# Kernel optimization log

Hardware: AMD Instinct MI355X
Metric: run time of the kernel (lower is better)

Reference implementation:

```python
import math
import jax
import jax.numpy as jnp
from jax import lax
import numpy as np

D_MODEL = 1024
BATCH = 8
SEQ = 2048
DEPTH = 2

HEAD_DIM = 64
N_HEADS = D_MODEL // HEAD_DIM
N_MIXERS = 4
GROUP_HEADS = N_HEADS // N_MIXERS
GROUP_WIDTH = GROUP_HEADS * HEAD_DIM
D_FF = 4 * D_MODEL
NORM_EPS = 1e-6
Q_BLOCK = 128
NEG_INF = -1e30
FORCE = 1e30
TINY = 1e-30
N_BUCKETS = 32
MAX_DISTANCE = 128
N_BIAS_HEADS = 3 * GROUP_HEADS
MOBA_BLOCK = 256
MOBA_TOPK = 3
MOBA_Q_CHUNK = 64
NSA_KV_DIM = HEAD_DIM
CMP_LEN = 32
CMP_STRIDE = 16
CMP_HIDDEN = 256
SLC_LEN = 64
SLC_TOPN = 4
WINDOW = 512
DIFF_HALF = HEAD_DIM // 2
SPLIT_SIZES = ((GROUP_WIDTH,) * 3
               + (GROUP_WIDTH,) * 3
               + (GROUP_WIDTH,)
               + (NSA_KV_DIM,) * 6
               + (3 * GROUP_HEADS,)
               + (GROUP_WIDTH,) * 3)
D_IN = sum(SPLIT_SIZES)


def _rmsnorm(x, g):
    xf = x.astype(jnp.float32)
    y = xf * lax.rsqrt(jnp.mean(xf * xf, axis=-1, keepdims=True) + NORM_EPS)
    return (y * g.astype(jnp.float32)).astype(x.dtype)


def _masked_softmax(logits, mask):
    s = jnp.where(mask, logits, NEG_INF)
    m = jnp.max(s, axis=-1, keepdims=True)
    e = jnp.where(mask, jnp.exp(s - m), 0.0)
    return e / jnp.maximum(jnp.sum(e, axis=-1, keepdims=True), TINY)


def _t5_bucket(dist):
    n = jnp.maximum(dist, 0)
    max_exact = N_BUCKETS // 2
    nf = jnp.maximum(n, 1).astype(jnp.float32)
    large = max_exact + (jnp.log(nf / max_exact) / math.log(MAX_DISTANCE / max_exact)
                         * (N_BUCKETS - max_exact)).astype(jnp.int32)
    large = jnp.minimum(large, N_BUCKETS - 1)
    return jnp.where(n < max_exact, n, large)


def _rel_bias(dist, table):
    return jnp.moveaxis(table[_t5_bucket(dist)], -1, 0).astype(jnp.float32)


def _rel_bias_per_head(dist, table):
    h = table.shape[1]
    h_idx = jnp.arange(h).reshape((1, h) + (1,) * (dist.ndim - 2))
    return table.T[h_idx, _t5_bucket(dist)].astype(jnp.float32)


def _heads(t, n_heads):
    b, s, _ = t.shape
    return t.reshape(b, s, n_heads, -1).transpose(0, 2, 1, 3)


def _merge_heads(t):
    b, h, s, d = t.shape
    return t.transpose(0, 2, 1, 3).reshape(b, s, h * d)


def _q_blocks(t, block):
    b, h, s = t.shape[:3]
    t = t.reshape((b, h, s // block, block) + t.shape[3:])
    return jnp.moveaxis(t, 2, 0)


def _unblock(t):
    t = jnp.moveaxis(t, 0, 2)
    b, h, n, blk = t.shape[:4]
    return t.reshape((b, h, n * blk) + t.shape[4:])


def stick_breaking_attention(q, k, v):
    b, h, s, d = q.shape
    scale = d ** -0.5
    kpos = jnp.arange(s)

    def one_block(args):
        qb, i = args
        qpos = i * Q_BLOCK + jnp.arange(Q_BLOCK)
        z = jnp.einsum('bhqd,bhkd->bhqk', qb, k).astype(jnp.float32) * scale
        mask = kpos[None, :] < qpos[:, None]
        log_keep = jnp.where(mask, -jax.nn.softplus(z), 0.0)
        suffix = lax.cumsum(log_keep, axis=3, reverse=True) - log_keep
        a = jnp.where(mask, jnp.exp(jax.nn.log_sigmoid(z) + suffix), 0.0)
        return jnp.einsum('bhqk,bhkd->bhqd', a.astype(v.dtype), v)

    out = lax.map(one_block, (_q_blocks(q, Q_BLOCK), jnp.arange(s // Q_BLOCK)))
    return _unblock(out)


def moba_attention(q, k, v, table):
    b, h, s, d = q.shape
    scale = d ** -0.5
    n_blk = -(-s // MOBA_BLOCK)
    pad = n_blk * MOBA_BLOCK - s
    k_blk = jnp.pad(k, ((0, 0), (0, 0), (0, pad), (0, 0))).reshape(b, h, n_blk, MOBA_BLOCK, d)
    v_blk = jnp.pad(v, ((0, 0), (0, 0), (0, pad), (0, 0))).reshape(b, h, n_blk, MOBA_BLOCK, d)
    k_mean = jnp.mean(k_blk.astype(jnp.float32), axis=3)
    n_sel = min(MOBA_TOPK, n_blk - 1)
    blk_ids = jnp.arange(n_blk)
    in_blk = jnp.arange(MOBA_BLOCK)
    b_idx = jnp.arange(b)[:, None, None, None]
    h_idx = jnp.arange(h)[None, :, None, None]

    def one_chunk(args):
        qc, i = args
        qpos = i * MOBA_Q_CHUNK + jnp.arange(MOBA_Q_CHUNK)
        own = (i * MOBA_Q_CHUNK) // MOBA_BLOCK
        k_own = lax.dynamic_index_in_dim(k_blk, own, axis=2, keepdims=False)
        v_own = lax.dynamic_index_in_dim(v_blk, own, axis=2, keepdims=False)
        dist_own = qpos[:, None] - (own * MOBA_BLOCK + in_blk)[None, :]
        s_own = (jnp.einsum('bhqd,bhkd->bhqk', qc, k_own).astype(jnp.float32) * scale
                 + _rel_bias(dist_own, table)[None])
        m_own = jnp.broadcast_to(dist_own >= 0, s_own.shape)
        if n_sel == 0:
            p = _masked_softmax(s_own, m_own)
            return jnp.einsum('bhqk,bhkd->bhqd', p.astype(v.dtype), v_own)
        gate = jnp.einsum('bhqd,bhnd->bhqn', qc.astype(jnp.float32), k_mean)
        gate = jnp.where(blk_ids < own, gate, NEG_INF)
        _, sel = lax.top_k(gate, n_sel)
        k_sel = k_blk[b_idx, h_idx, sel]
        v_sel = v_blk[b_idx, h_idx, sel]
        sel_pos = sel[..., None] * MOBA_BLOCK + in_blk
        dist_sel = qpos[:, None, None] - sel_pos
        s_sel = (jnp.einsum('bhqd,bhqnkd->bhqnk', qc, k_sel).astype(jnp.float32) * scale
                 + _rel_bias_per_head(dist_sel, table))
        m_sel = jnp.broadcast_to((sel < own)[..., None], s_sel.shape)
        n_flat = n_sel * MOBA_BLOCK
        s_all = jnp.concatenate([s_sel.reshape(b, h, MOBA_Q_CHUNK, n_flat), s_own], axis=-1)
        m_all = jnp.concatenate([m_sel.reshape(b, h, MOBA_Q_CHUNK, n_flat), m_own], axis=-1)
        p = _masked_softmax(s_all, m_all)
        p_sel = p[..., :n_flat].reshape(s_sel.shape)
        p_own = p[..., n_flat:]
        return (jnp.einsum('bhqnk,bhqnkd->bhqd', p_sel.astype(v.dtype), v_sel)
                + jnp.einsum('bhqk,bhkd->bhqd', p_own.astype(v.dtype), v_own))

    out = lax.map(one_chunk, (_q_blocks(q, MOBA_Q_CHUNK), jnp.arange(s // MOBA_Q_CHUNK)))
    return _unblock(out)


def nsa_attention(q, k_c, v_c, k_s, v_s, k_w, v_w, gates, pos_k, pos_v, wk1, wk2, wv1, wv2, table):
    b, h, s, d = q.shape
    scale = d ** -0.5
    tpos = jnp.arange(s)
    n_cmp = (s - CMP_LEN) // CMP_STRIDE + 1
    cmp_idx = np.arange(n_cmp)[:, None] * CMP_STRIDE + np.arange(CMP_LEN)[None, :]
    cmp_end = jnp.asarray(cmp_idx[:, -1])

    def compress(t, pos, w1, w2):
        blocks = t[:, cmp_idx] + pos
        return jax.nn.gelu(blocks.reshape(b, n_cmp, CMP_LEN * d) @ w1) @ w2

    kc = compress(k_c, pos_k, wk1, wk2)
    vc = compress(v_c, pos_v, wv1, wv2)
    dist_c = tpos[:, None] - cmp_end[None, :]
    s_c = (jnp.einsum('bhtd,bcd->bhtc', q, kc).astype(jnp.float32) * scale
           + _rel_bias(dist_c, table)[None])
    p_c = _masked_softmax(s_c, dist_c >= 0)
    o_cmp = jnp.einsum('bhtc,bcd->bhtd', p_c.astype(vc.dtype), vc)
    n_slc = s // SLC_LEN
    n_top = min(SLC_TOPN, n_slc)
    s_start = np.arange(n_slc) * SLC_LEN
    cover = np.clip(np.minimum(cmp_idx[:, -1][:, None], (s_start + SLC_LEN - 1)[None, :])
                    - np.maximum(cmp_idx[:, 0][:, None], s_start[None, :]) + 1, 0, None) / CMP_LEN
    importance = jnp.einsum('btc,cj->btj', jnp.sum(p_c, axis=1), jnp.asarray(cover, jnp.float32))
    own = tpos // SLC_LEN
    blk = jnp.arange(n_slc)
    imp = jnp.where(blk[None, :] == own[:, None], FORCE,
                    jnp.where(blk[None, :] < own[:, None], importance, NEG_INF))
    _, sel = lax.top_k(imp, n_top)
    n_qb = s // Q_BLOCK
    sel_b = sel.reshape(b, n_qb, Q_BLOCK, n_top).transpose(1, 0, 2, 3)
    ks_blk = k_s.reshape(b, n_slc, SLC_LEN, d)
    vs_blk = v_s.reshape(b, n_slc, SLC_LEN, d)
    kw_pad = jnp.pad(k_w, ((0, 0), (WINDOW, 0), (0, 0)))
    vw_pad = jnp.pad(v_w, ((0, 0), (WINDOW, 0), (0, 0)))
    b_idx = jnp.arange(b)[:, None, None]
    in_slc = jnp.arange(SLC_LEN)
    in_win = jnp.arange(WINDOW + Q_BLOCK)

    def one_block(args):
        qb, selc, i = args
        qpos = i * Q_BLOCK + jnp.arange(Q_BLOCK)
        k_sel = ks_blk[b_idx, selc]
        v_sel = vs_blk[b_idx, selc]
        dist_s = qpos[:, None, None] - (selc[..., None] * SLC_LEN + in_slc)
        s_s = (jnp.einsum('bhqd,bqnkd->bhqnk', qb, k_sel).astype(jnp.float32) * scale
               + jnp.moveaxis(table[_t5_bucket(dist_s)], -1, 1).astype(jnp.float32))
        m_s = jnp.broadcast_to((dist_s >= 0)[:, None], s_s.shape)
        flat = (b, h, Q_BLOCK, n_top * SLC_LEN)
        p_s = _masked_softmax(s_s.reshape(flat), m_s.reshape(flat)).reshape(s_s.shape)
        o_s = jnp.einsum('bhqnk,bqnkd->bhqd', p_s.astype(v_sel.dtype), v_sel)
        kw = lax.dynamic_slice_in_dim(kw_pad, i * Q_BLOCK, WINDOW + Q_BLOCK, axis=1)
        vw = lax.dynamic_slice_in_dim(vw_pad, i * Q_BLOCK, WINDOW + Q_BLOCK, axis=1)
        kpos = i * Q_BLOCK - WINDOW + in_win
        dist_w = qpos[:, None] - kpos[None, :]
        m_w = (dist_w >= 0) & (dist_w < WINDOW) & (kpos[None, :] >= 0)
        s_w = (jnp.einsum('bhqd,bkd->bhqk', qb, kw).astype(jnp.float32) * scale
               + _rel_bias(dist_w, table)[None])
        p_w = _masked_softmax(s_w, m_w)
        o_w = jnp.einsum('bhqk,bkd->bhqd', p_w.astype(vw.dtype), vw)
        return o_s, o_w

    o_slc, o_win = lax.map(one_block, (_q_blocks(q, Q_BLOCK), sel_b, jnp.arange(n_qb)))
    o_slc, o_win = _unblock(o_slc), _unblock(o_win)
    g = jax.nn.sigmoid(gates.astype(jnp.float32)).reshape(b, s, 3, h).transpose(2, 0, 3, 1)[..., None]
    g = g.astype(q.dtype)
    return g[0] * o_cmp + g[1] * o_slc + g[2] * o_win


def diff_attention(q, k, v, lam, table):
    s = q.shape[2]
    scale = q.shape[-1] ** -0.5
    kpos = jnp.arange(s)

    def one_block(args):
        qb, i = args
        qpos = i * Q_BLOCK + jnp.arange(Q_BLOCK)
        dist = qpos[:, None] - kpos[None, :]
        sc = (jnp.einsum('bhqcd,bhkcd->bhcqk', qb, k).astype(jnp.float32) * scale
              + _rel_bias(dist, table)[None, :, None])
        p = _masked_softmax(sc, dist >= 0)
        w = p[:, :, 0] - lam * p[:, :, 1]
        return jnp.einsum('bhqk,bhkd->bhqd', w.astype(v.dtype), v)

    out = lax.map(one_block, (_q_blocks(q, Q_BLOCK), jnp.arange(s // Q_BLOCK)))
# ... rest of the reference not shown
```

## Files before the change

### kernel.hip

```cpp
#include <hip/hip_runtime.h>
#include <hip/hip_cooperative_groups.h>
#include <cstdio>
#include <cstdint>
namespace cg = cooperative_groups;

namespace pg8 {
#define PG8_LAS __attribute__((address_space(3)))
typedef unsigned short bf16_t;
typedef short bf16x8 __attribute__((ext_vector_type(8)));
typedef float f32x4 __attribute__((ext_vector_type(4)));
typedef unsigned u32x4 __attribute__((ext_vector_type(4)));
constexpr int BM = 256, BK = 64, HALF = 128, HTB = HALF * BK * 2  , STAGE_BYTES = 8 * HTB, NXCD = 8, WGM = 8;

__host__ __device__ __forceinline__ int lds_byte(int r, int c) { const int st = (r >> 4) * 2 + (c >> 5), rr = r & 15, cc = c & 31, ob = rr * 64 + cc * 2; return st * 1024 + (ob ^ (((ob >> 9) & 1) << 5)); }
__host__ __device__ __forceinline__ void stage_rc(int b, int& R, int& C) { const int st = b / 1024, sb = b % 1024, swz = sb ^ (((sb >> 9) & 1) << 5); R = (st >> 1) * 16 + swz / 64; C = (st & 1) * 32 + (swz % 64) / 2; }
__host__ __device__ __forceinline__ int perm32(int rho) { const int n = rho >> 4, i = rho & 15; return 8 * (i >> 2) + 4 * n + (i & 3); }

struct Unit { int pm, pn; };
struct Gemm { const bf16_t* A; const bf16_t* Bt; int M, N, K; };

struct StaticOrder {
    int nM, nN, nwg, G, c;
    __host__ __device__ void init(int M, int N, int G_, int c_) { nM = M / BM; nN = N / BM; nwg = nM * nN; G = G_; c = c_; }
    __host__ __device__ bool next(int i, Unit& u) const {
// ... 561 lines not shown
            for (int db = 0; db < 2; ++db) { const s16x4 l = lo[2 * s2 + db], h = hh[2 * s2 + db];
                const bf16x8 vf = {l[0], l[1], l[2], l[3], h[0], h[1], h[2], h[3]};
                o[db] = MFMA32(vf, pk[2 * half + s2], o[db]); }
    }
}
__device__ __forceinline__ void osm(f32x16& p0, f32x16& p1, float& m, float& l, f32x16 (&o)[2]) {
    float mx = fmaxf(p0[0], p1[0]);
#pragma unroll
    for (int i = 1; i < 16; ++i) mx = fmaxf(mx, fmaxf(p0[i], p1[i]));
    mx = fmaxf(mx, xhalf(mx));
    const float mn = fmaxf(m, mx);
    if (__any(mn > m)) { const float al = __builtin_amdgcn_exp2f(m - mn); l *= al;
#pragma unroll
        for (int i = 0; i < 16; ++i) { o[0][i] *= al; o[1][i] *= al; }
        m = mn; }
    float s = 0.f;
#pragma unroll
    for (int i = 0; i < 16; ++i) { p0[i] = __builtin_amdgcn_exp2f(p0[i] - m); p1[i] = __builtin_amdgcn_exp2f(p1[i] - m); s += p0[i] + p1[i]; }
    l += s;
}
template <bool CAUSAL> __device__ __forceinline__ void bias_mask(f32x16& p0, f32x16& p1, float c2, const LAS float* b2e, int tq, int s0, int hi, bool near, bool diag) {
    if (!near) { const float bc = b2e[64 + 127];
#pragma unroll
        for (int i = 0; i < 16; ++i) { p0[i] = fmaf(p0[i], c2, bc); p1[i] = fmaf(p1[i], c2, bc); }
    } else {
        const int rel = tq - s0 - 4 * hi;
        const LAS float* bp = b2e + (rel + 64 - 63);
#pragma unroll
        for (int i = 0; i < 16; ++i) { const int k0 = (i & 3) + 8 * (i >> 2);
            p0[i] = fmaf(p0[i], c2, bp[63 - k0]); p1[i] = fmaf(p1[i], c2, bp[63 - k0 - 32]); }
        if (CAUSAL && diag) {
#pragma unroll
            for (int i = 0; i < 16; ++i) { const int k0 = (i & 3) + 8 * (i >> 2);
                if (rel < k0) p0[i] = -INFINITY; if (rel < k0 + 32) p1[i] = -INFINITY; } }
    }
}

constexpr float SM_THR = 8.0f;
__device__ __forceinline__ float max32(const f32x16& p0, const f32x16& p1) {
    float a = fmaxf(fmaxf(p0[0], p0[1]), p1[0]), b = fmaxf(fmaxf(p0[2], p0[3]), p1[1]); a = fmaxf(fmaxf(a, p1[2]), p1[3]);
#pragma unroll
    for (int r = 4; r < 16; r += 4) { a = fmaxf(fmaxf(a, p0[r]), p0[r + 1]); b = fmaxf(fmaxf(b, p0[r + 2]), p0[r + 3]); a = fmaxf(fmaxf(a, p1[r]), p1[r + 1]); b = fmaxf(fmaxf(b, p1[r + 2]), p1[r + 3]); }
    return fmaxf(a, b);
}
template <bool LANEMASK, bool LOWER> __device__ __forceinline__ void soft(f32x16& p0, f32x16& p1, float c2, const LAS float* b2e, int rel, bool near, bool diag, bool mine, bool low, int r1,
                                                                          float& m, float& l, f32x16 (&o)[2]) {
    const float bc = b2e[64 + 127];
    if (near) {
        const LAS float* bp = b2e + 12 * BEXT + (rel + 64 - 63);
#pragma unroll
        for (int i = 0; i < 16; ++i) { const int k0 = (i & 3) + 8 * (i >> 2); p0[i] += bp[63 - k0]; p1[i] += bp[63 - k0 - 32]; }
        if (diag) {
#pragma unroll
            for (int i = 0; i < 16; ++i) { const int k0 = (i & 3) + 8 * (i >> 2); if (rel < k0) p0[i] = -INFINITY; if (rel < k0 + 32) p1[i] = -INFINITY; } }
    }
    if (LOWER && low) {
#pragma unroll
        for (int i = 0; i < 16; ++i) { const int k0 = (i & 3) + 8 * (i >> 2); if (k0 < r1) p0[i] = -INFINITY; if (k0 + 32 < r1) p1[i] = -INFINITY; } }
    float tm = max32(p0, p1); tm = fmaxf(tm, xhalf(tm)); tm = fmaf(tm, c2, bc);
    if (LANEMASK && !mine) tm = -INFINITY;
    const float mn = tm > m + SM_THR ? tm : m, al = __builtin_amdgcn_exp2f(m - mn);
    m = mn; l *= al;
#pragma unroll
    for (int i = 0; i < 16; ++i) { o[0][i] *= al; o[1][i] *= al; }
    float off = bc - m; if (LANEMASK && !mine) off = -INFINITY;
    float s = 0.f;
#pragma unroll
    for (int i = 0; i < 16; ++i) { p0[i] = __builtin_amdgcn_exp2f(fmaf(p0[i], c2, off)); p1[i] = __builtin_amdgcn_exp2f(fmaf(p1[i], c2, off)); s += p0[i] + p1[i]; }
    l += s;
}
template <int D0, int ND> __device__ __forceinline__ void qk_issue(f32x16& p0, f32x16& p1, const LAS unsigned char* kb, const bf16x8 (&q)[4], int lane) {
#pragma unroll
    for (int i = 0; i < 16; ++i) { p0[i] = 0.f; p1[i] = 0.f; }
    qk<D0, ND>(p0, p1, kb, q, lane);
}
#define SOFT_PV(LM, LW, P0, P1, VB, O, M, L, NEAR, DIAG, MINE, LOW, R1) do { soft<LM, LW>(P0, P1, c2, b2, tq - s0_ - 4 * hi, NEAR, DIAG, MINE, LOW, R1, M, L, O); \
    bf16x8 pk_[4] = {pack8(P0, 0), pack8(P0, 1), pack8(P1, 0), pack8(P1, 1)}; pv(O, VB, pk_, lane); } while (0)

template <int D0, int ND, bool LM> __device__ __forceinline__ void causal_pass(const bf16_t* kbase, const bf16_t* vbase, LAS unsigned char* lds, const bf16x8 (&q)[4], float c2, const LAS float* b2,
        int tq, int tq0, int hi, int lane, int wave, int nt, int own, unsigned sel, float& m, float& l, f32x16 (&o)[2]) {
#pragma unroll
    for (int k = 0; k < 4; ++k) if (k < nt) dma_tile(kbase, vbase, 64 * k, lds, k, wave, lane);
    END_STEP(-1, nt);
    f32x16 sc0, sc1;
    int sl = 0, sl4 = 4;
    for (int j = 0; j < nt; ++j) {
        const LAS unsigned char* vb = lds + sl * SLOT_B + SLOT_V; const int sn = sl == NSLOT - 1 ? 0 : sl + 1;
        if (j + 4 < nt) dma_tile(kbase, vbase, 64 * (j + 4), lds, sl4, wave, lane);
        for (int rep = 0; rep < 2; ++rep) {
          qk_issue<D0, ND>(sc0, sc1, lds + sl * SLOT_B, q, lane); __builtin_amdgcn_sched_barrier(0);
          const int s0_ = 64 * j, nb = j >> 2; const bool mine = nb >= own || ((sel >> nb) & 1u);
          SOFT_PV(LM, false, sc0, sc1, vb, o, m, l, (tq0 - (s0_ + 63)) < 113, (s0_ + 63) > tq0, mine, false, 0); __builtin_amdgcn_sched_barrier(0); }
        END_STEP(j, nt);
        sl = sn; sl4 = sl4 == NSLOT - 1 ? 0 : sl4 + 1; }
}

__device__ __forceinline__ void diff_unit(const bf16_t* proj, const float* subln, float lam, float post, bf16_t* mixed, LAS unsigned char* lds, int b, int h, int qb) {
    const int tid = opq_tid(), lane = tid & 63, wave = __builtin_amdgcn_readfirstlane(tid >> 6), hi = lane >> 5;
    const int tq0 = qb * 256 + wave * 32, tq = tq0 + (lane & 31);
    const bf16_t* kbase = proj + (size_t)b * SEQ * LDP + C_DFK + h * 64; const bf16_t* vbase = proj + (size_t)b * SEQ * LDP + C_DFV + h * 64;
    const LAS float* b2 = (const LAS float*)(lds + L_BIAS) + (8 + h) * BEXT;
    bf16x8 q[4];
    { const bf16_t* qrow = proj + ((size_t)b * SEQ + tq) * LDP + C_DFQ + h * 64 + hi * 8;
#pragma unroll
      for (int d0 = 0; d0 < 4; ++d0) q[d0] = *(const bf16x8*)(qrow + d0 * 16); }
    const float c2 = 0.17677669529663687f * LOG2E;
    float m1 = -1e30f, m2 = -1e30f, l1 = 0.f, l2 = 0.f; f32x16 o1[2], o2[2];
#pragma unroll
    for (int i = 0; i < 16; ++i) { o1[0][i] = 0.f; o1[1][i] = 0.f; o2[0][i] = 0.f; o2[1][i] = 0.f; }
    causal_pass<0, 2, false>(kbase, vbase, lds, q, c2, b2, tq, tq0, hi, lane, wave, 4 * (qb + 1), 0, 0u, m1, l1, o1);
    l1 += xhalf(l1);
    { const float r1 = 1.0f / fmaxf(l1, TINY);
#pragma unroll
      for (int i = 0; i < 16; ++i) { o1[0][i] *= r1; o1[1][i] *= r1; } }
    causal_pass<2, 2, false>(kbase, vbase, lds, q, c2, b2, tq, tq0, hi, lane, wave, 4 * (qb + 1), 0, 0u, m2, l2, o2);
    l2 += xhalf(l2);
    const float r1 = 1.0f, r2 = lam / fmaxf(l2, TINY);
    float ss = 0.f;
#pragma unroll
    for (int db = 0; db < 2; ++db)
#pragma unroll
        for (int i = 0; i < 16; ++i) { const float v = o1[db][i] * r1 - o2[db][i] * r2; o1[db][i] = v; ss = fmaf(v, v, ss); }
    ss += xhalf(ss);
    const float rs = post / sqrtf(ss * (1.0f / 64.0f) + 1e-6f);
    bf16_t* orow = mixed + ((size_t)b * SEQ + tq) * DM + 768 + h * 64;
#pragma unroll
    for (int db = 0; db < 2; ++db)
#pragma unroll
        for (int g = 0; g < 4; ++g) { const int d = 32 * db + 8 * g + 4 * hi; const f32x4 gn = *(const f32x4*)(subln + d);
            uint2 w; w.x = pk2(o1[db][4 * g] * rs * gn[0], o1[db][4 * g + 1] * rs * gn[1]); w.y = pk2(o1[db][4 * g + 2] * rs * gn[2], o1[db][4 * g + 3] * rs * gn[3]);
            *(uint2*)(orow + d) = w; }
}

__device__ __forceinline__ void store_ot(bf16_t* orow, const f32x16 (&o)[2], float sc, int hi) {
#pragma unroll
    for (int db = 0; db < 2; ++db)
#pragma unroll
        for (int g = 0; g < 4; ++g) { uint2 w; w.x = pk2(o[db][4 * g] * sc, o[db][4 * g + 1] * sc); w.y = pk2(o[db][4 * g + 2] * sc, o[db][4 * g + 3] * sc);
            *(uint2*)(orow + 32 * db + 8 * g + 4 * hi) = w; }
}

__device__ __forceinline__ void moba_unit(const bf16_t* proj, const float* kmean, bf16_t* mixed, LAS unsigned char* lds, int b, int h, int own) {
    const int tid = opq_tid(), lane = tid & 63, wave = __builtin_amdgcn_readfirstlane(tid >> 6), hi = lane >> 5;
    const int tq0 = own * 256 + wave * 32, tq = tq0 + (lane & 31);
    const bf16_t* kbase = proj + (size_t)b * SEQ * LDP + C_MBK + h * 64; const bf16_t* vbase = proj + (size_t)b * SEQ * LDP + C_MBV + h * 64;
    const LAS float* b2 = (const LAS float*)(lds + L_BIAS) + (0 + h) * BEXT;
    bf16x8 q[4];
    { const bf16_t* qrow = proj + ((size_t)b * SEQ + tq) * LDP + C_MBQ + h * 64 + hi * 8;
#pragma unroll
      for (int d0 = 0; d0 < 4; ++d0) q[d0] = *(const bf16x8*)(qrow + d0 * 16); }
    unsigned sel = 0u;
    { float g[7];
#pragma unroll
      for (int n = 0; n < 7; ++n) { float a = 0.f;
          if (n < own) { const float* km = kmean + ((size_t)(b * 4 + h) * 8 + n) * 64 + hi * 8;
#pragma unroll
              for (int d0 = 0; d0 < 4; ++d0) { const f32x4 k0 = *(const f32x4*)(km + d0 * 16), k1 = *(const f32x4*)(km + d0 * 16 + 4); const u32x4 qw = __builtin_bit_cast(u32x4, q[d0]);
                  a = fmaf(bflo(qw.x), k0[0], a); a = fmaf(bfhi(qw.x), k0[1], a); a = fmaf(bflo(qw.y), k0[2], a); a = fmaf(bfhi(qw.y), k0[3], a);
                  a = fmaf(bflo(qw.z), k1[0], a); a = fmaf(bfhi(qw.z), k1[1], a); a = fmaf(bflo(qw.w), k1[2], a); a = fmaf(bfhi(qw.w), k1[3], a); } }
          g[n] = a + xhalf(a); }
#pragma unroll
      for (int r = 0; r < 3; ++r) { int best = -1; float bv = -3.0e38f;
#pragma unroll
          for (int n = 0; n < 7; ++n) if (n < own && !((sel >> n) & 1u) && g[n] > bv) { bv = g[n]; best = n; }
          if (best >= 0) sel |= 1u << best; } }
    const float c2 = 0.125f * LOG2E;
    float m = -1e30f, l = 0.f; f32x16 o[2];
#pragma unroll
    for (int i = 0; i < 16; ++i) { o[0][i] = 0.f; o[1][i] = 0.f; }
    causal_pass<0, 4, true>(kbase, vbase, lds, q, c2, b2, tq, tq0, hi, lane, wave, 4 * (own + 1), own, sel, m, l, o);
    l += xhalf(l);
    store_ot(mixed + ((size_t)b * SEQ + tq) * DM + 256 + h * 64, o, 1.0f / fmaxf(l, TINY), hi);
}

constexpr int L_IMP = L_MISC, L_WM = L_IMP + 4 * 64 * 33 * 4, L_NSA_END = L_WM + 64;
__device__ __forceinline__ void nsa_unit(const bf16_t* proj, const bf16_t* kc, const bf16_t* vc, bf16_t* mixed, LAS unsigned char* lds, int b, int own) {
    const int tid = opq_tid(), lane = tid & 63, wave = __builtin_amdgcn_readfirstlane(tid >> 6), hi = lane >> 5, hd = wave >> 1, qs = wave & 1;
// ... 226 lines not shown
    const int n = item & 7, bh = item >> 3, b = bh >> 2, h = bh & 3, d = tid & 63, part = tid >> 6;
    const bf16_t* kb = proj + ((size_t)b * SEQ + n * 256 + part * 32) * LDP + C_MBK + h * 64 + d;
    float a = 0.f;
    for (int i = 0; i < 32; ++i) a += __uint_as_float((unsigned)kb[(size_t)i * LDP] << 16);
    scr[part * 64 + d] = a;
    __syncthreads();
    if (tid < 64) { float s = 0.f;
#pragma unroll
        for (int p = 0; p < 8; ++p) s += scr[p * 64 + tid];
        kmean[(size_t)item * 64 + tid] = s * (1.0f / 256.0f); }
    __syncthreads();
}
__device__ __forceinline__ void prep_compress_naive(const bf16_t* proj, const float* pos, const float* w1, const float* w2, bf16_t* outp, int col0, LAS float* scr, int b, int c, int tid) {
    LAS float* a = scr;
    LAS float* part = scr + 2048;
    LAS float* hid = scr + 2560;
    for (int i = tid; i < 2048; i += 512) { const int l = i >> 6, d = i & 63;
        a[i] = __uint_as_float((unsigned)proj[((size_t)b * SEQ + 16 * c + l) * LDP + col0 + d] << 16) + pos[i]; }
    __syncthreads();
    { const int j = tid & 255, kh = tid >> 8; float s = 0.f; const float* w = w1 + (size_t)kh * 1024 * 256 + j; const LAS float* ap = a + kh * 1024;
      for (int k = 0; k < 1024; ++k) s = fmaf(ap[k], w[(size_t)k * 256], s);
      part[kh * 256 + j] = s; }
    __syncthreads();
    if (tid < 256) hid[tid] = gelu_tanh(part[tid] + part[256 + tid]);
    __syncthreads();
    if (tid < 64) { float s = 0.f;
        for (int j = 0; j < 256; ++j) s = fmaf(hid[j], w2[j * 64 + tid], s);
        outp[((size_t)b * 128 + c) * 64 + tid] = (bf16_t)f2bf(s); }
    __syncthreads();
}

__global__ void __launch_bounds__(512, 2) hybrid_fwd(Args args) {
    extern __shared__ __attribute__((aligned(16))) unsigned char lds_raw[];
    cg::grid_group grid = cg::this_grid();
    LAS unsigned char* lds = (LAS unsigned char*)lds_raw;
    volatile LAS unsigned* xb_st = (volatile LAS unsigned*)(lds + LDS_BYTES - 16);
    if (threadIdx.x < 2) xb_st[threadIdx.x] = 0u;
    __syncthreads();
    if (threadIdx.x == 0) (void)xb_add(&((unsigned*)(opq(args.ws) + WS_BAR))[XB_XCNT(xb_xcc_id())], 1u);
#define XBAR() do { XcdBarrier xb_; xb_.bar = (unsigned*)(opq(args.ws) + WS_BAR); xb_.x = xb_xcc_id(); xb_.st = xb_st; xcd_barrier(xb_); } while (0)

    {
        const int tid = opq_tid(), lane = tid & 63, wave = __builtin_amdgcn_readfirstlane(tid >> 6), G = gridDim.x, bid = blockIdx.x, gw = bid * 8 + wave, NGW = G * 8;
        unsigned char* ws = opq(args.ws);
        float* rowss = (float*)(ws + WS_ROWSS); float* bt = (float*)(ws + WS_BIAS); bf16_t* xb = (bf16_t*)(ws + WS_XB);
        const float* x_in = args.in[0]; const float* rel_bias = args.in[15];
        for (int i = bid * 512 + tid; i < 4 * M_TOK; i += G * 512) rowss[M_TOK + i] = 0.f;
        for (int i = bid * 512 + tid; i < 12 * 128; i += G * 512) { const int col = i >> 7, d = i & 127; bt[i] = rel_bias[t5_bucket(d) * 12 + col]; }
        if (bid == 0 && wave < DEPTH) { const float* lv = args.in[13] + wave * 128; float a = 0.f, c2 = 0.f;
            if (lane < 32) { a = lv[lane] * lv[32 + lane]; c2 = lv[64 + lane] * lv[96 + lane]; }
            a = wave_sum(a); c2 = wave_sum(c2);
            if (lane == 0) ((float*)(ws + WS_LAM))[wave] = expf(a) - expf(c2) + (0.8f - 0.6f * expf(-0.3f * (float)wave)); }
        LAS float* scr = (LAS float*)lds + wave * (64 * 33);
        constexpr int T_IN = 16 * 93, T_OUT = 16 * 32, T_UP = 16 * 128, T_DOWN = 64 * 32, T_C1 = 32 * 8, T_C2 = 4 * 2, T_LAYER = T_IN + T_OUT + T_UP + T_DOWN + 2 * T_C1 + 2 * T_C2;
        for (int it = gw; it < DEPTH * T_LAYER; it += NGW) {
            const int layer = it / T_LAYER; int r = it % T_LAYER;
            if (r < T_IN) { transpose_item<true>(args.in[1] + (size_t)layer * DM * D_IN, args.in[5] + layer * DM, (bf16_t*)(ws + WS_WIN) + (size_t)layer * LDP * DM, DM, D_IN, r / 93, r % 93, scr, lane); continue; } r -= T_IN;
            if (r < T_OUT) { transpose_item<false>(args.in[2] + (size_t)layer * DM * DM, nullptr, (bf16_t*)(ws + WS_WOUT) + (size_t)layer * DM * DM, DM, DM, r / 32, r % 32, scr, lane); continue; } r -= T_OUT;
            if (r < T_UP) { transpose_item<false>(args.in[3] + (size_t)layer * DM * DFF, args.in[6] + layer * DM, (bf16_t*)(ws + WS_WUP) + (size_t)layer * DFF * DM, DM, DFF, r / 128, r % 128, scr, lane); continue; } r -= T_UP;
            if (r < T_DOWN) { transpose_item<false>(args.in[4] + (size_t)layer * DFF * DM, nullptr, (bf16_t*)(ws + WS_WDOWN) + (size_t)layer * DM * DFF, DFF, DM, r / 32, r % 32, scr, lane); continue; } r -= T_DOWN;
            if (r < 2 * T_C1) { const int kv = r / T_C1; r %= T_C1; transpose_item<false>(args.in[kv ? 11 : 9] + (size_t)layer * 2048 * 256, nullptr, (bf16_t*)(ws + WS_CW1) + (size_t)(layer * 2 + kv) * 256 * 2048, 2048, 256, r / 8, r % 8, scr, lane); continue; } r -= 2 * T_C1;
            { const int kv = r / T_C2; r %= T_C2; transpose_item<false>(args.in[kv ? 12 : 10] + (size_t)layer * 256 * 64, nullptr, (bf16_t*)(ws + WS_CW2) + (size_t)(layer * 2 + kv) * 64 * 256, 256, 64, r / 2, r % 2, scr, lane); }
        }
        for (int m = gw; m < M_TOK; m += NGW) {
            const f32x4* xr = (const f32x4*)(x_in + (size_t)m * DM) + lane; f32x4 v[4]; float s = 0.f;
#pragma unroll
            for (int j = 0; j < 4; ++j) { v[j] = xr[64 * j]; s += (v[j].x * v[j].x + v[j].y * v[j].y) + (v[j].z * v[j].z + v[j].w * v[j].w); }
            s = wave_sum(s); if (lane == 0) rowss[m] = s;
            unsigned long long* o8 = (unsigned long long*)(xb + (size_t)m * DM) + lane;
#pragma unroll
            for (int j = 0; j < 4; ++j) o8[64 * j] = (unsigned long long)pk2(v[j].x, v[j].y) | ((unsigned long long)pk2(v[j].z, v[j].w) << 32);
        }
    }
    if (args.ws == nullptr) grid.sync();
    XBAR();

    for (int layer = 0; layer < DEPTH; ++layer) {
#ifndef NO_P1
        { unsigned char* ws = opq(args.ws); const int G = gridDim.x, bid = blockIdx.x;
          pg8::Gemm g{(const bf16_t*)(ws + WS_XB), (const bf16_t*)(ws + WS_WIN) + (size_t)layer * LDP * DM, M_TOK, LDP, DM}; pg8::StaticOrder S; S.init(M_TOK, LDP, G, bid);
          pg8::EpiScale<0> E{(bf16_t*)(ws + WS_PROJ), LDP, (const float*)(ws + WS_ROWSS) + (size_t)(2 * layer) * M_TOK, 1.0f / DM};
          pg8::gemm_phase<pg8::EpiScale<0>, pg8::StaticOrder, true, true>(lds, g, S, E); }
#endif
        XBAR();
        { unsigned char* ws = opq(args.ws); const int tid = opq_tid(), G = gridDim.x, bid = blockIdx.x;
          const bf16_t* proj = (const bf16_t*)(ws + WS_PROJ); LAS float* scr = (LAS float*)lds;
          if (bid == 0) { ((bf16_t*)(ws + WS_KC))[((tid >> 6) * 128 + 127) * 64 + (tid & 63)] = 0; ((bf16_t*)(ws + WS_VC))[((tid >> 6) * 128 + 127) * 64 + (tid & 63)] = 0; }
          { const int lane = tid & 63, gw = bid * 8 + __builtin_amdgcn_readfirstlane(tid >> 6);
            for (int it = G * 8 - 1 - gw; it < 256; it += G * 8) at::kmean_item(proj, (float*)(ws + WS_KMEAN), it, lane); }
          for (int it = bid; it < 64; it += G) {
              const int kv = it >> 5, tile = it & 31;
              at::compress_unit(proj, kv ? C_NVC : C_NKC, args.in[kv ? 8 : 7] + layer * 2048, (const bf16_t*)(ws + WS_CW1) + (size_t)(layer * 2 + kv) * 256 * 2048,
                                (const bf16_t*)(ws + WS_CW2) + (size_t)(layer * 2 + kv) * 64 * 256, (bf16_t*)(ws + (kv ? WS_VC : WS_KC)), lds, tile);
          } }
        XBAR();
#ifndef NO_P3
        { unsigned char* ws = opq(args.ws); const int tid = opq_tid(), lane = tid & 63, wave = __builtin_amdgcn_readfirstlane(tid >> 6), G = gridDim.x, bid = blockIdx.x, gw = bid * 8 + wave, NGW = G * 8;
          const bf16_t* proj = (const bf16_t*)(ws + WS_PROJ); bf16_t* mixed = (bf16_t*)(ws + WS_MIXED); const float* bt = (const float*)(ws + WS_BIAS);
          const float lambda_init = 0.8f - 0.6f * expf(-0.3f * (float)layer);
          const float lam = ((const float*)(ws + WS_LAM))[layer];
#ifndef NO_NAIVE
          { const int tid_n = opq_tid(), lane_n = tid_n & 63; LAS float* imp = (LAS float*)lds + tid_n;
            for (int wi = gw; wi < 4096; wi += NGW) {
              const int mixer = wi & 3, r = wi >> 2, tb = 31 - (r & 31), bh = r >> 5, b = bh >> 2, h = bh & 3, t0 = tb * 64;
#ifdef NAIVE_SB
              if (mixer == 0) naive_sb(proj, mixed, b, h, t0, lane_n);
#endif
#ifdef NAIVE_MOBA
              if (mixer == 1) naive_moba(proj, (const float*)(ws + WS_KMEAN), bt, mixed, b, h, t0, lane_n);
#endif
#ifdef NAIVE_NSA
              if (mixer == 2) naive_nsa(proj, (const bf16_t*)(ws + WS_KC), (const bf16_t*)(ws + WS_VC), bt, (float*)(ws + WS_NSATMP), mixed, imp, b, h, t0, lane_n);
#endif
#ifdef NAIVE_DIFF
              if (mixer == 3) naive_diff(proj, bt, args.in[14] + layer * 64, lam, 1.0f - lambda_init, mixed, b, h, t0, lane_n);
#endif
            } }
#endif
          __syncthreads();
          for (int i = tid; i < 12 * at::BEXT; i += 512) { const int col = i / at::BEXT, d = i % at::BEXT - 64; const float bv = bt[col * 128 + imin(imax(d, 0), 127)] * at::LOG2E, bfar = bt[col * 128 + 127] * at::LOG2E;
              ((LAS float*)(lds + at::L_BIAS))[i] = bv; ((LAS float*)(lds + at::L_BIAS))[12 * at::BEXT + i] = (bv - bfar) / ((col < 8 ? 0.125f : 0.17677669529663687f) * at::LOG2E); }
          __syncthreads();
          { unsigned* qhead = (unsigned*)(ws + WS_QCTR) + layer * 64;
            volatile LAS int* slotp = (volatile LAS int*)(lds + LDS_BYTES - 32);
            for (;;) {
                if (tid == 0) *slotp = (int)atomicAdd(qhead, 1u);
                __syncthreads();
                const int s = *slotp;
                __syncthreads();
                if (s >= 1024) break;
                if (s < 768) { const int r = s / 96, w = s % 96, type = w >> 5, i = w & 31;
                    if (type == 0) at::diff_unit(proj, args.in[14] + layer * 64, lam, 1.0f - lambda_init, mixed, lds, i >> 2, i & 3, 7 - r);
                    else if (type == 1) at::nsa_unit(proj, (const bf16_t*)(ws + WS_KC), (const bf16_t*)(ws + WS_VC), mixed, lds, i & 7, 31 - 4 * r - (i >> 3));
                    else at::moba_unit(proj, (const float*)(ws + WS_KMEAN), mixed, lds, i >> 2, i & 3, 7 - r); }
                else { const int i = s - 768; at::sb_unit(proj, mixed, lds, (i & 31) >> 2, i & 3, 7 - (i >> 5)); }
            } }
          }
#endif
        XBAR();
#ifndef NO_P4
        { unsigned char* ws = opq(args.ws); const int G = gridDim.x, bid = blockIdx.x; float* xres = opq(args.out);
          pg8::Gemm g{(const bf16_t*)(ws + WS_MIXED), (const bf16_t*)(ws + WS_WOUT) + (size_t)layer * DM * DM, M_TOK, DM, DM}; pg8::StaticOrder S; S.init(M_TOK, DM, G, bid);
          pg8::EpiResidual E{layer == 0 ? args.in[0] : (const float*)xres, xres, (bf16_t*)(ws + WS_XB), (float*)(ws + WS_ROWSS) + (size_t)(2 * layer + 1) * M_TOK, DM};
          pg8::gemm_phase<pg8::EpiResidual, pg8::StaticOrder, true, true>(lds, g, S, E); }
#endif
        XBAR();
#ifndef NO_P5
        { unsigned char* ws = opq(args.ws); const int G = gridDim.x, bid = blockIdx.x;
          pg8::Gemm g{(const bf16_t*)(ws + WS_XB), (const bf16_t*)(ws + WS_WUP) + (size_t)layer * DFF * DM, M_TOK, DFF, DM}; pg8::StaticOrder S; S.init(M_TOK, DFF, G, bid);
          pg8::EpiScale<1> E{(bf16_t*)(ws + WS_PROJ), DFF, (const float*)(ws + WS_ROWSS) + (size_t)(2 * layer + 1) * M_TOK, 1.0f / DM};
          pg8::gemm_phase<pg8::EpiScale<1>, pg8::StaticOrder, true, true>(lds, g, S, E); }
#endif
        XBAR();
#ifndef NO_P6
        { unsigned char* ws = opq(args.ws); const int G = gridDim.x, bid = blockIdx.x; float* xres = opq(args.out);
          pg8::Gemm g{(const bf16_t*)(ws + WS_PROJ), (const bf16_t*)(ws + WS_WDOWN) + (size_t)layer * DM * DFF, M_TOK, DM, DFF}; pg8::StaticOrder S; S.init(M_TOK, DM, G, bid);
          pg8::EpiResidual E{xres, xres, (bf16_t*)(ws + WS_XB), (float*)(ws + WS_ROWSS) + (size_t)(2 * layer + 2) * M_TOK, DM};
          pg8::gemm_phase<pg8::EpiResidual, pg8::StaticOrder, true, true>(lds, g, S, E); }
#endif
        XBAR();
    }
    { const int tid = opq_tid(), lane = tid & 63, wave = __builtin_amdgcn_readfirstlane(tid >> 6), gw = blockIdx.x * 8 + wave, NGW = gridDim.x * 8;
      float* xres = opq(args.out); const float* final_norm = args.in[16];
      for (int m = gw; m < M_TOK; m += NGW) {
        f32x4* xr = (f32x4*)(xres + (size_t)m * DM) + lane; const f32x4* gr = (const f32x4*)final_norm + lane; f32x4 v[4]; float s = 0.f;
#pragma unroll
        for (int j = 0; j < 4; ++j) { v[j] = xr[64 * j]; s += (v[j].x * v[j].x + v[j].y * v[j].y) + (v[j].z * v[j].z + v[j].w * v[j].w); }
        const float rs = 1.0f / sqrtf(wave_sum(s) * (1.0f / DM) + 1e-6f);
#pragma unroll
        for (int j = 0; j < 4; ++j) xr[64 * j] = v[j] * rs * gr[64 * j];
      } }
}

extern "C" void kernel_launch(void* const* d_in, const int* in_sizes, int n_in, void* d_out, int out_size, void* d_ws, size_t ws_size, hipStream_t stream) {
    static int grid = 0;
    if (grid == 0) {
        int dev = 0, cus = 0, per_cu = 0;
        if (n_in != 17 || out_size != M_TOK * DM || ws_size < WS_END) { fprintf(stderr, "kernel_launch: unexpected shapes (n_in %d out %d ws %zu)\n", n_in, out_size, ws_size); grid = -1; return; }
        (void)hipGetDevice(&dev); (void)hipDeviceGetAttribute(&cus, hipDeviceAttributeMultiprocessorCount, dev);
        if (hipFuncSetAttribute((const void*)hybrid_fwd, hipFuncAttributeMaxDynamicSharedMemorySize, LDS_BYTES) != hipSuccess) { fprintf(stderr, "kernel_launch: hipFuncSetAttribute failed\n"); grid = -1; return; }
        if (hipOccupancyMaxActiveBlocksPerMultiprocessor(&per_cu, (const void*)hybrid_fwd, 512, LDS_BYTES) != hipSuccess || per_cu < 1) { fprintf(stderr, "kernel_launch: occupancy query gave %d\n", per_cu); grid = -1; return; }
        grid = cus * per_cu;
    }
    if (grid < 0) return;
    if (hipMemsetAsync((char*)d_ws + WS_BAR, 0, 16384, stream) != hipSuccess) { fprintf(stderr, "kernel_launch: hipMemsetAsync failed\n"); return; }
    Args a{};
    for (int i = 0; i < 17; ++i) a.in[i] = (const float*)d_in[i];
    a.out = (float*)d_out; a.ws = (unsigned char*)d_ws;
    void* kargs[] = {&a};
    hipError_t e = hipLaunchCooperativeKernel((const void*)hybrid_fwd, dim3(grid), dim3(512), kargs, LDS_BYTES, stream);
    if (e != hipSuccess) fprintf(stderr, "cooperative launch failed: %s (grid %d)\n", hipGetErrorString(e), grid);
}
```

Before: 1.666 ms.

## Fold NSA compression and MoBA key-mean prep into attention work queue; software-pipeline QK

Removes the separate prep phase and its grid barrier. The NSA compression tiles and MoBA key-mean items now become the first entries of the dynamic attention work queue. A global counter with release/acquire fences gates the NSA and MoBA units, while diff and stick-breaking units run without waiting. Separately, the causal pass loop is double-buffered: the QK scores for the next tile are issued before the softmax/PV of the current tile, so matrix work overlaps the exp work. This adds spin-waiting, and the extra score registers may raise register pressure.

```diff
diff --git a/kernel.hip b/kernel.hip
--- a/kernel.hip
+++ b/kernel.hip
@@ -667,17 +667,19 @@
 #pragma unroll
     for (int k = 0; k < 4; ++k) if (k < nt) dma_tile(kbase, vbase, 64 * k, lds, k, wave, lane);
     END_STEP(-1, nt);
-    f32x16 sc0, sc1;
+    f32x16 sc0, sc1, sn0, sn1;
+    qk_issue<D0, ND>(sc0, sc1, lds, q, lane);
     int sl = 0, sl4 = 4;
-    for (int j = 0; j < nt; ++j) {
-        const LAS unsigned char* vb = lds + sl * SLOT_B + SLOT_V; const int sn = sl == NSLOT - 1 ? 0 : sl + 1;
-        if (j + 4 < nt) dma_tile(kbase, vbase, 64 * (j + 4), lds, sl4, wave, lane);
-        for (int rep = 0; rep < 2; ++rep) {
-          qk_issue<D0, ND>(sc0, sc1, lds + sl * SLOT_B, q, lane); __builtin_amdgcn_sched_barrier(0);
-          const int s0_ = 64 * j, nb = j >> 2; const bool mine = nb >= own || ((sel >> nb) & 1u);
-          SOFT_PV(LM, false, sc0, sc1, vb, o, m, l, (tq0 - (s0_ + 63)) < 113, (s0_ + 63) > tq0, mine, false, 0); __builtin_amdgcn_sched_barrier(0); }
-        END_STEP(j, nt);
-        sl = sn; sl4 = sl4 == NSLOT - 1 ? 0 : sl4 + 1; }
+#define MB_STEP(C0, C1, N0, N1, j) do { \
+        const LAS unsigned char* vb = lds + sl * SLOT_B + SLOT_V; const int sn = sl == NSLOT - 1 ? 0 : sl + 1; \
+        if ((j) + 4 < nt) dma_tile(kbase, vbase, 64 * ((j) + 4), lds, sl4, wave, lane); \
+        qk_issue<D0, ND>(N0, N1, lds + ((j) + 1 < nt ? sn : sl) * SLOT_B, q, lane); __builtin_amdgcn_sched_barrier(0);     \
+        { const int s0_ = 64 * (j), nb = (j) >> 2; const bool mine = nb >= own || ((sel >> nb) & 1u); \
+          SOFT_PV(LM, false, C0, C1, vb, o, m, l, (tq0 - (s0_ + 63)) < 113, (s0_ + 63) > tq0, mine, false, 0); __builtin_amdgcn_sched_barrier(0); } \
+        END_STEP(j, nt); \
+        sl = sn; sl4 = sl4 == NSLOT - 1 ? 0 : sl4 + 1; } while (0)
+    for (int j = 0; j < nt; j += 2) { MB_STEP(sc0, sc1, sn0, sn1, j); MB_STEP(sn0, sn1, sc0, sc1, j + 1); }
+#undef MB_STEP
 }
 
 __device__ __forceinline__ void diff_unit(const bf16_t* proj, const float* subln, float lam, float post, bf16_t* mixed, LAS unsigned char* lds, int b, int h, int qb) {
@@ -1070,17 +1072,6 @@
           pg8::EpiScale<0> E{(bf16_t*)(ws + WS_PROJ), LDP, (const float*)(ws + WS_ROWSS) + (size_t)(2 * layer) * M_TOK, 1.0f / DM};
           pg8::gemm_phase<pg8::EpiScale<0>, pg8::StaticOrder, true, true>(lds, g, S, E); }
 #endif
-        XBAR();
-        { unsigned char* ws = opq(args.ws); const int tid = opq_tid(), G = gridDim.x, bid = blockIdx.x;
-          const bf16_t* proj = (const bf16_t*)(ws + WS_PROJ); LAS float* scr = (LAS float*)lds;
-          if (bid == 0) { ((bf16_t*)(ws + WS_KC))[((tid >> 6) * 128 + 127) * 64 + (tid & 63)] = 0; ((bf16_t*)(ws + WS_VC))[((tid >> 6) * 128 + 127) * 64 + (tid & 63)] = 0; }
-          { const int lane = tid & 63, gw = bid * 8 + __builtin_amdgcn_readfirstlane(tid >> 6);
-            for (int it = G * 8 - 1 - gw; it < 256; it += G * 8) at::kmean_item(proj, (float*)(ws + WS_KMEAN), it, lane); }
-          for (int it = bid; it < 64; it += G) {
-              const int kv = it >> 5, tile = it & 31;
-              at::compress_unit(proj, kv ? C_NVC : C_NKC, args.in[kv ? 8 : 7] + layer * 2048, (const bf16_t*)(ws + WS_CW1) + (size_t)(layer * 2 + kv) * 256 * 2048,
-                                (const bf16_t*)(ws + WS_CW2) + (size_t)(layer * 2 + kv) * 64 * 256, (bf16_t*)(ws + (kv ? WS_VC : WS_KC)), lds, tile);
-          } }
         XBAR();
 #ifndef NO_P3
         { unsigned char* ws = opq(args.ws); const int tid = opq_tid(), lane = tid & 63, wave = __builtin_amdgcn_readfirstlane(tid >> 6), G = gridDim.x, bid = blockIdx.x, gw = bid * 8 + wave, NGW = G * 8;
@@ -1106,22 +1097,40 @@
             } }
 #endif
           __syncthreads();
-          for (int i = tid; i < 12 * at::BEXT; i += 512) { const int col = i / at::BEXT, d = i % at::BEXT - 64; const float bv = bt[col * 128 + imin(imax(d, 0), 127)] * at::LOG2E, bfar = bt[col * 128 + 127] * at::LOG2E;
-              ((LAS float*)(lds + at::L_BIAS))[i] = bv; ((LAS float*)(lds + at::L_BIAS))[12 * at::BEXT + i] = (bv - bfar) / ((col < 8 ? 0.125f : 0.17677669529663687f) * at::LOG2E); }
+#define FILL_BIAS_TABLES() do { for (int i_ = tid; i_ < 12 * at::BEXT; i_ += 512) { const int col_ = i_ / at::BEXT, d_ = i_ % at::BEXT - 64; const float bv_ = bt[col_ * 128 + imin(imax(d_, 0), 127)] * at::LOG2E, bfar_ = bt[col_ * 128 + 127] * at::LOG2E; \
+              ((LAS float*)(lds + at::L_BIAS))[i_] = bv_; ((LAS float*)(lds + at::L_BIAS))[12 * at::BEXT + i_] = (bv_ - bfar_) / ((col_ < 8 ? 0.125f : 0.17677669529663687f) * at::LOG2E); } } while (0)
+          FILL_BIAS_TABLES();
           __syncthreads();
-          { unsigned* qhead = (unsigned*)(ws + WS_QCTR) + layer * 64;
+          { unsigned* qhead = (unsigned*)(ws + WS_QCTR) + layer * 64; unsigned* prep_done = (unsigned*)(ws + WS_QCTR) + 128 + layer * 64;
             volatile LAS int* slotp = (volatile LAS int*)(lds + LDS_BYTES - 32);
+            bool prep_seen = false;
             for (;;) {
                 if (tid == 0) *slotp = (int)atomicAdd(qhead, 1u);
                 __syncthreads();
                 const int s = *slotp;
                 __syncthreads();
-                if (s >= 1024) break;
-                if (s < 768) { const int r = s / 96, w = s % 96, type = w >> 5, i = w & 31;
-                    if (type == 0) at::diff_unit(proj, args.in[14] + layer * 64, lam, 1.0f - lambda_init, mixed, lds, i >> 2, i & 3, 7 - r);
-                    else if (type == 1) at::nsa_unit(proj, (const bf16_t*)(ws + WS_KC), (const bf16_t*)(ws + WS_VC), mixed, lds, i & 7, 31 - 4 * r - (i >> 3));
-                    else at::moba_unit(proj, (const float*)(ws + WS_KMEAN), mixed, lds, i >> 2, i & 3, 7 - r); }
-                else { const int i = s - 768; at::sb_unit(proj, mixed, lds, (i & 31) >> 2, i & 3, 7 - (i >> 5)); }
+                if (s >= 1120) break;
+                if (s < 96) {
+                    if (s < 64) { const int kv = s >> 5, tile = s & 31;
+                        if (tile == 0) ((bf16_t*)(ws + (kv ? WS_VC : WS_KC)))[((tid >> 6) * 128 + 127) * 64 + (tid & 63)] = 0;
+                        at::compress_unit(proj, kv ? C_NVC : C_NKC, args.in[kv ? 8 : 7] + layer * 2048, (const bf16_t*)(ws + WS_CW1) + (size_t)(layer * 2 + kv) * 256 * 2048,
+                                          (const bf16_t*)(ws + WS_CW2) + (size_t)(layer * 2 + kv) * 64 * 256, (bf16_t*)(ws + (kv ? WS_VC : WS_KC)), lds, tile); }
+                    else at::kmean_item(proj, (float*)(ws + WS_KMEAN), (s - 64) * 8 + wave, lane);
+                    if (s < 64) FILL_BIAS_TABLES();
+                    asm volatile("s_waitcnt vmcnt(0)" ::: "memory");
+                    __syncthreads();
+                    if (tid == 0) { __builtin_amdgcn_fence(__ATOMIC_RELEASE, "agent"); asm volatile("s_waitcnt vmcnt(0)" ::: "memory"); __hip_atomic_fetch_add(prep_done, 1u, __ATOMIC_RELAXED, __HIP_MEMORY_SCOPE_AGENT); }
+                    continue;
+                }
+                if (s < 352) { const int i = s - 96; at::diff_unit(proj, args.in[14] + layer * 64, lam, 1.0f - lambda_init, mixed, lds, (i & 31) >> 2, i & 3, 7 - (i >> 5)); continue; }
+                if (s >= 864) { const int i = s - 864; at::sb_unit(proj, mixed, lds, (i & 31) >> 2, i & 3, 7 - (i >> 5)); continue; }
+                if (!prep_seen) {
+                    if (tid == 0) { while (__hip_atomic_load(prep_done, __ATOMIC_RELAXED, __HIP_MEMORY_SCOPE_AGENT) < 96u) __builtin_amdgcn_s_sleep(8);
+                                    __builtin_amdgcn_fence(__ATOMIC_ACQUIRE, "agent"); asm volatile("s_waitcnt vmcnt(0)" ::: "memory"); }
+                    __syncthreads(); prep_seen = true; }
+                { const int r = (s - 352) >> 6, w = (s - 352) & 63, i = w & 31;
+                  if (w < 32) at::nsa_unit(proj, (const bf16_t*)(ws + WS_KC), (const bf16_t*)(ws + WS_VC), mixed, lds, i & 7, 31 - 4 * r - (i >> 3));
+                  else at::moba_unit(proj, (const float*)(ws + WS_KMEAN), mixed, lds, i >> 2, i & 3, 7 - r); }
             } }
           }
 #endif
```

Result: faster. 1.409 ms (-15.4%).
